# Performance work log

Hardware: AMD Instinct MI355X
Metric: run time of the kernel (lower is better)

The kernel has to match this reference:

```python
import jax, jax.numpy as jnp
from jax import lax
import numpy as np

D_MODEL = 1024
BATCH = 16
SEQ = 2048
DEPTH = 2
DEC_BATCH = 1
DEC_SEQ = 16384

N_MIXERS = 2
D_FF = 2816
PLE_DIM = 256
NORM_EPS = 1e-6
RW_HEAD = 64
RW_HEADS = D_MODEL // RW_HEAD
RW_DECAY_LORA = 64
RW_ICLR_LORA = 64
RW_GATE_LORA = 128
RW_LNX_EPS = 64e-5
NA_HEAD = 32
NA_HEADS = D_MODEL // NA_HEAD
GRID_W = 64
NA_KH_MAX = 8
NA_KW = 16
NA_QB = 16
NA_KVB = NA_QB + NA_KW
N_RWKV = (DEPTH + 1) // 2
N_NA = DEPTH // 2


def rms_norm(x, gain):
    xf = x.astype(jnp.float32)
    y = xf * lax.rsqrt(jnp.mean(xf * xf, axis=-1, keepdims=True) + NORM_EPS)
    return (y * gain.astype(jnp.float32)).astype(x.dtype)


def swiglu(x, w_in, w_out):
    gate, up = jnp.split(x @ w_in, 2, axis=-1)
    return (jax.nn.silu(gate) * up) @ w_out


def _heads(t):
    return t.reshape(t.shape[:-1] + (RW_HEADS, RW_HEAD)).astype(jnp.float32)


def rwkv7_bidir_scan(r, w, k, v, kk, a):
    def step(s, inp):
        r_t, w_t, k_t, v_t, kk_t, a_t = inp
        s_kk = jnp.einsum('zbhvk,zbhk->zbhv', s, kk_t)
        s = (s * w_t[..., None, :]
             - s_kk[..., :, None] * (kk_t * a_t)[..., None, :]
             + v_t[..., :, None] * k_t[..., None, :])
        return s, jnp.einsum('zbhvk,zbhk->zbhv', s, r_t)
    xs = tuple(jnp.moveaxis(t, 2, 0) for t in (r, w, k, v, kk, a))
    z, b, _, h, n = r.shape
    s0 = jnp.zeros((z, b, h, n, n), jnp.float32)
    _, y = lax.scan(step, s0, xs)
    return jnp.moveaxis(y, 0, 2)


def rwkv7_time_mix(x, mu, w_rkv, w0, w1, w2, a0, a1, a2, g1, g2, k_k, k_a, r_k, lnx_w, lnx_b, w_o):
    bsz, seq, d = x.shape
    f32 = jnp.float32
    prev = jnp.pad(x[:, :-1], ((0, 0), (1, 0), (0, 0)))
    nxt = jnp.pad(x[:, 1:], ((0, 0), (0, 1), (0, 0)))
    xm = x[None] + (0.5 * (prev + nxt) - x)[None] * mu[:, None, None, :]
    r, k, v = jnp.einsum('nbtd,nde->nbte', xm[:3], w_rkv)
    xw, xa, xg = xm[3], xm[4], xm[5]
    w_lora = jnp.einsum('zbtr,zrd->zbtd', jnp.tanh(jnp.einsum('btd,zdr->zbtr', xw, w1)), w2)
    log_w = -jax.nn.softplus(-(w0[:, None, None, :] + w_lora).astype(f32)) - 0.5
    decay = jnp.exp(-jnp.exp(log_w))
    a = jax.nn.sigmoid((a0[:, None, None, :]
                        + jnp.einsum('zbtr,zrd->zbtd', jnp.einsum('btd,zdr->zbtr', xa, a1), a2)).astype(f32))
    g = jax.nn.sigmoid(xg @ g1) @ g2
    kd = k.astype(f32)[None] * (1.0 + (a - 1.0) * k_a.astype(f32))
    kk = _heads(k * k_k)
    kk = kk * lax.rsqrt(jnp.maximum(jnp.sum(kk * kk, axis=-1, keepdims=True), 1e-24))
    rh, vh, kdh, ah, wh = _heads(r), _heads(v), _heads(kd), _heads(a), _heads(decay)
    both = lambda t: jnp.stack([t, jnp.flip(t, axis=1)])
    per_dir = lambda t: jnp.stack([t[0], jnp.flip(t[1], axis=1)])
    y = rwkv7_bidir_scan(both(rh), per_dir(wh), per_dir(kdh), both(vh), both(kk), per_dir(ah))
    y = y[0] + jnp.flip(y[1], axis=1)
    mean = jnp.mean(y, axis=-1, keepdims=True)
    var = jnp.mean(jnp.square(y - mean), axis=-1, keepdims=True)
    yn = (y - mean) * lax.rsqrt(var + RW_LNX_EPS)
    yn = yn * _heads(lnx_w) + _heads(lnx_b)
    bonus = jnp.sum(rh[None] * kdh * r_k.astype(f32), axis=(0, -1))[..., None] * vh
    out = (yn + bonus).reshape(bsz, seq, d).astype(x.dtype) * g
    return out @ w_o


def _na_column_layout():
    ncb = GRID_W // NA_QB
    q_cols = np.arange(ncb)[:, None] * NA_QB + np.arange(NA_QB)[None, :]
    kv_start = np.clip(np.arange(ncb) * NA_QB - NA_KW // 2, 0, GRID_W - NA_KVB)
    kv_cols = kv_start[:, None] + np.arange(NA_KVB)[None, :]
    win_start = np.clip(q_cols - NA_KW // 2, 0, GRID_W - NA_KW)
    kc = kv_cols[:, None, :]
    col_mask = (kc >= win_start[:, :, None]) & (kc < win_start[:, :, None] + NA_KW)
    col_idx = np.clip(kc - q_cols[:, :, None], -(NA_KW - 1), NA_KW - 1) + NA_KW - 1
    return kv_cols, col_mask, col_idx


def neighbourhood_attention(x, w_qkv, b_qkv, rpb, w_o, b_o):
    bsz, seq, d = x.shape
    rows = seq // GRID_W
    kh = min(NA_KH_MAX, rows)
    ncb = GRID_W // NA_QB
    kv_cols, col_mask, col_idx = _na_column_layout()
    q, k, v = jnp.split(x @ w_qkv + b_qkv, 3, axis=-1)
    grid = lambda t: t.reshape(bsz, rows, GRID_W, NA_HEADS, NA_HEAD)
    q, k, v = grid(q) * (NA_HEAD ** -0.5), grid(k), grid(v)
    rpb_c = rpb[:, :, col_idx]
    mask = col_mask[:, :, None, :]

    def row_block(i):
        rs = jnp.clip(i - kh // 2, 0, rows - kh)
        q_i = lax.dynamic_index_in_dim(q, i, axis=1, keepdims=False).reshape(bsz, ncb, NA_QB, NA_HEADS, NA_HEAD)
        k_i = lax.dynamic_slice_in_dim(k, rs, kh, axis=1)[:, :, kv_cols]
        v_i = lax.dynamic_slice_in_dim(v, rs, kh, axis=1)[:, :, kv_cols]
        s = jnp.einsum('bcqhd,brckhd->bhcqrk', q_i, k_i).astype(jnp.float32)
        row_idx = rs + jnp.arange(kh) - i + NA_KH_MAX - 1
        bias = jnp.transpose(rpb_c[:, row_idx], (0, 2, 3, 1, 4)).astype(jnp.float32)
        s = jnp.where(mask, s + bias, -1e30)
        pr = jax.nn.softmax(s.reshape(s.shape[:4] + (kh * NA_KVB,)), axis=-1).reshape(s.shape)
        o = jnp.einsum('bhcqrk,brckhd->bcqhd', pr.astype(v.dtype), v_i)
        return o.reshape(bsz, GRID_W, d)

    o = lax.map(row_block, jnp.arange(rows))
    o = jnp.moveaxis(o, 0, 1).reshape(bsz, seq, d)
    return o @ w_o + b_o


def encoder_trunk(x, p, prm):
    h = x
    for i in range(DEPTH):
        j = i // N_MIXERS
        h = h + 0.5 * swiglu(rms_norm(h, prm['ffn_norm'][i, 0]), prm['ffn_w_in'][i, 0], prm['ffn_w_out'][i, 0])
        hn = rms_norm(h, prm['mix_norm'][i])
        if i % N_MIXERS == 0:
            h = h + rwkv7_time_mix(hn, prm['rw_mu'][j], prm['rw_w_rkv'][j], prm['rw_w0'][j], prm['rw_w1'][j],
                                   prm['rw_w2'][j], prm['rw_a0'][j], prm['rw_a1'][j], prm['rw_a2'][j],
                                   prm['rw_g1'][j], prm['rw_g2'][j], prm['rw_k_k'][j], prm['rw_k_a'][j],
                                   prm['rw_r_k'][j], prm['rw_lnx_w'][j], prm['rw_lnx_b'][j], prm['rw_w_o'][j])
        else:
            h = h + neighbourhood_attention(hn, prm['na_w_qkv'][j], prm['na_b_qkv'][j], prm['na_rpb'][j],
                                            prm['na_w_o'][j], prm['na_b_o'][j])
        h = h + 0.5 * swiglu(rms_norm(h, prm['ffn_norm'][i, 1]), prm['ffn_w_in'][i, 1], prm['ffn_w_out'][i, 1])
        gate = jax.nn.sigmoid(rms_norm(h, prm['ple_norm'][i]) @ prm['ple_w_gate'][i])
        h = h + gate * (p[i] @ prm['ple_w_proj'][i])
    return rms_norm(h, prm['final_norm'])


def setup_inputs(seed: int = 0) -> dict:
    key = jax.random.key(seed)
    ks = iter(jax.random.split(key, 48))
    f32 = jnp.float32
    nrm = lambda shape, scale: jax.random.normal(next(ks), shape, f32) * scale
    uni = lambda shape, lo, hi: jax.random.uniform(next(ks), shape, f32, lo, hi)
    D = D_MODEL
    return {
        'x_prompt': nrm((BATCH, SEQ, D), 1.0),
        'x_sample': nrm((DEC_BATCH, DEC_SEQ, D), 1.0),
        'p_prompt': nrm((DEPTH, BATCH, SEQ, PLE_DIM), 1.0),
        'p_sample': nrm((DEPTH, DEC_BATCH, DEC_SEQ, PLE_DIM), 1.0),
        'ffn_norm': 1.0 + nrm((DEPTH, 2, D), 0.02),
        'ffn_w_in': nrm((DEPTH, 2, D, 2 * D_FF), D ** -0.5),
        'ffn_w_out': nrm((DEPTH, 2, D_FF, D), D_FF ** -0.5),
        'mix_norm': 1.0 + nrm((DEPTH, D), 0.02),
        'ple_norm': 1.0 + nrm((DEPTH, D), 0.02),
        'ple_w_gate': nrm((DEPTH, D, D), D ** -0.5),
        'ple_w_proj': nrm((DEPTH, PLE_DIM, D), PLE_DIM ** -0.5),
        'final_norm': 1.0 + nrm((D,), 0.02),
        'rw_mu': uni((N_RWKV, 6, D), 0.0, 1.0),
        'rw_w_rkv': nrm((N_RWKV, 3, D, D), D ** -0.5),
        'rw_w0': uni((N_RWKV, 2, D), -6.0, 1.0),
        'rw_w1': nrm((N_RWKV, 2, D, RW_DECAY_LORA), D ** -0.5),
        'rw_w2': nrm((N_RWKV, 2, RW_DECAY_LORA, D), 0.5 * RW_DECAY_LORA ** -0.5),
        'rw_a0': nrm((N_RWKV, 2, D), 0.5),
        'rw_a1': nrm((N_RWKV, 2, D, RW_ICLR_LORA), D ** -0.5),
        'rw_a2': nrm((N_RWKV, 2, RW_ICLR_LORA, D), 0.5 * RW_ICLR_LORA ** -0.5),
        'rw_g1': nrm((N_RWKV, D, RW_GATE_LORA), D ** -0.5),
        'rw_g2': nrm((N_RWKV, RW_GATE_LORA, D), RW_GATE_LORA ** -0.5),
        'rw_k_k': 1.0 + nrm((N_RWKV, D), 0.02),
        'rw_k_a': 1.0 + nrm((N_RWKV, D), 0.02),
        'rw_r_k': nrm((N_RWKV, RW_HEADS, RW_HEAD), 0.1),
        'rw_lnx_w': 1.0 + nrm((N_RWKV, D), 0.02),
        'rw_lnx_b': nrm((N_RWKV, D), 0.02),
        'rw_w_o': nrm((N_RWKV, D, D), D ** -0.5),
        'na_w_qkv': nrm((N_NA, D, 3 * D), D ** -0.5),
        'na_b_qkv': nrm((N_NA, 3 * D), 0.02),
        'na_rpb': nrm((N_NA, NA_HEADS, 2 * NA_KH_MAX - 1, 2 * NA_KW - 1), 0.1),
        'na_w_o': nrm((N_NA, D, D), D ** -0.5),
        'na_b_o': nrm((N_NA, D), 0.02),
    }


def reference(x_prompt, x_sample, p_prompt, p_sample, ffn_norm, ffn_w_in, ffn_w_out, mix_norm, ple_norm,
              ple_w_gate, ple_w_proj, final_norm, rw_mu, rw_w_rkv, rw_w0, rw_w1, rw_w2, rw_a0, rw_a1, rw_a2,
              rw_g1, rw_g2, rw_k_k, rw_k_a, rw_r_k, rw_lnx_w, rw_lnx_b, rw_w_o, na_w_qkv, na_b_qkv, na_rpb,
              na_w_o, na_b_o):
    prm = dict(ffn_norm=ffn_norm, ffn_w_in=ffn_w_in, ffn_w_out=ffn_w_out, mix_norm=mix_norm,
               ple_norm=ple_norm, ple_w_gate=ple_w_gate, ple_w_proj=ple_w_proj, final_norm=final_norm,
               rw_mu=rw_mu, rw_w_rkv=rw_w_rkv, rw_w0=rw_w0, rw_w1=rw_w1, rw_w2=rw_w2, rw_a0=rw_a0,
               rw_a1=rw_a1, rw_a2=rw_a2, rw_g1=rw_g1, rw_g2=rw_g2, rw_k_k=rw_k_k, rw_k_a=rw_k_a,
               rw_r_k=rw_r_k, rw_lnx_w=rw_lnx_w, rw_lnx_b=rw_lnx_b, rw_w_o=rw_w_o, na_w_qkv=na_w_qkv,
               na_b_qkv=na_b_qkv, na_rpb=na_rpb, na_w_o=na_w_o, na_b_o=na_b_o)
    y_prompt = encoder_trunk(x_prompt, p_prompt, prm)
    y_sample = encoder_trunk(x_sample, p_sample, prm)
    return (y_prompt, y_sample)
```

## Files before the change

kernel.hip:

```cpp
#include <hip/hip_runtime.h>
#include <hip/hip_cooperative_groups.h>
#include <cstdio>
#include <cstdint>
namespace cg = cooperative_groups;

typedef unsigned short u16;
using bf16x8 = __attribute__((ext_vector_type(8))) short;
using f32x4 = __attribute__((ext_vector_type(4))) float;
using f32x2 = __attribute__((ext_vector_type(2))) float;
using i32x4 = __attribute__((ext_vector_type(4))) int;
typedef __attribute__((address_space(3))) char LDSC;
typedef __attribute__((address_space(3))) unsigned LDSU;
typedef __attribute__((address_space(3))) bf16x8 LDS_BF8;

constexpr int MT = 49152;
constexpr int MPROMPT = 32768;
constexpr int MR = MT;
constexpr int D = 1024;
constexpr int DFF = 2816;
constexpr int NTHR = 512;

constexpr size_t SZ_WIN = (size_t)5632 * 1024 * 2;
constexpr size_t SZ_WOUT = (size_t)1024 * 2816 * 2;
constexpr size_t OFF_WIN = 0;
// ... 348 lines not shown
      } } while (0)
    f32x4 h_m[4]; uint2 a_m[4]; float f_m[4][2];
    EPI_LOAD(0);
#pragma unroll
    for (int k = 0; k < 4; ++k) { h_m[k] = h_n[k]; a_m[k] = a_n[k]; f_m[k][0] = f_n[k][0]; }
    EPI_LOAD(1);
#pragma unroll
    for (int m = 0; m < 8; ++m) {
      f32x4 h_c[4]; uint2 a_c[4]; float f_c[4][2];
#pragma unroll
      for (int k = 0; k < 4; ++k) { h_c[k] = h_m[k]; a_c[k] = a_m[k]; f_c[k][0] = f_m[k][0];
                                    h_m[k] = h_n[k]; a_m[k] = a_n[k]; f_m[k][0] = f_n[k][0]; }
      if (m + 2 < 8) EPI_LOAD(m + 2);
      SLAB_WRITE(m);
#pragma unroll
      for (int k = 0; k < 4; ++k) {
        const int rl = k * 4 + fq, row = brow + wr * 128 + m * 16 + rl;
        const int col = cb + fr * 4;
        f32x4 v = *(const LDSF4*)(scr + rl * 68 + fr * 4);
        if constexpr (EPI == E_RESID || EPI == E_PLEGATE) {
          size_t grow = (size_t)(g.rowoff + row);
          float* hp = g.h + grow * D + col;
          f32x4 hv = h_c[k];
          if constexpr (EPI == E_PLEGATE) {
            float rs = rstd_of(f_c[k][0]);
            uint2 pb = a_c[k];
            hv[0] += sigm(v[0] * rs) * bf2f((u16)(pb.x & 0xffff));
            hv[1] += sigm(v[1] * rs) * bf2f((u16)(pb.x >> 16));
            hv[2] += sigm(v[2] * rs) * bf2f((u16)(pb.y & 0xffff));
            hv[3] += sigm(v[3] * rs) * bf2f((u16)(pb.y >> 16));
          } else {
#pragma unroll
            for (int e = 0; e < 4; ++e) hv[e] += g.scale * v[e] + bs[e];
          }
          *(f32x4*)hp = hv;
          if (g.hb != nullptr) {
            uint2 pk; pk.x = pack2(hv[0], hv[1]); pk.y = pack2(hv[2], hv[3]);
            *(uint2*)(g.hb + grow * D + col) = pk;
          }
          float sq = rowsum16(hv[0] * hv[0] + hv[1] * hv[1] + hv[2] * hv[2] + hv[3] * hv[3]);
          if (fr == 0) atomicAdd(g.ss_out + grow, sq);
        } else if constexpr (EPI == E_PLEPROJ) {
          uint2 pk; pk.x = pack2(v[0], v[1]); pk.y = pack2(v[2], v[3]);
          *(uint2*)(g.o0 + (size_t)row * D + col) = pk;
        } else if constexpr (EPI == E_RKV) {
          if (cb < 3072) {
            u16* buf = g.o0 + (size_t)(cb >> 10) * ((size_t)MR * 1024);
            uint2 pk; pk.x = pack2(v[0], v[1]); pk.y = pack2(v[2], v[3]);
            *(uint2*)(buf + (size_t)row * D + (cb & 1023) + fr * 4) = pk;
          } else if (cb < 3456) {
            int which = (cb - 3072) >> 7, c0 = (cb - 3072) & 127;
            u16* buf = g.o1 + (size_t)which * ((size_t)MR * 128);
            if (which == 0) { v[0] = tanhf(v[0]); v[1] = tanhf(v[1]); v[2] = tanhf(v[2]); v[3] = tanhf(v[3]); }
            else if (which == 2) { v[0] = sigm(v[0]); v[1] = sigm(v[1]); v[2] = sigm(v[2]); v[3] = sigm(v[3]); }
            uint2 pk; pk.x = pack2(v[0], v[1]); pk.y = pack2(v[2], v[3]);
            *(uint2*)(buf + (size_t)row * 128 + c0 + fr * 4) = pk;
          }
        } else if constexpr (EPI == E_RWFIN) {
          const int head = cb >> 6;
          size_t idx = (size_t)row * D + col;
          uint2 a0 = *(const uint2*)(g.o0 + idx), a1 = *(const uint2*)(g.o1 + idx), vv = *(const uint2*)(g.o2 + idx);
          float y[4];
          y[0] = bf2f((u16)(a0.x & 0xffff)) + bf2f((u16)(a1.x & 0xffff));
          y[1] = bf2f((u16)(a0.x >> 16)) + bf2f((u16)(a1.x >> 16));
          y[2] = bf2f((u16)(a0.y & 0xffff)) + bf2f((u16)(a1.y & 0xffff));
          y[3] = bf2f((u16)(a0.y >> 16)) + bf2f((u16)(a1.y >> 16));
          float mean = rowsum16(y[0] + y[1] + y[2] + y[3]) * (1.f / 64.f);
#pragma unroll
          for (int e = 0; e < 4; ++e) y[e] -= mean;
          float inv = rsqrtf(rowsum16(y[0] * y[0] + y[1] * y[1] + y[2] * y[2] + y[3] * y[3]) * (1.f / 64.f) + 64e-5f);
          float bon = g.f0[(size_t)row * 16 + head] + g.f0[(size_t)MR * 16 + (size_t)row * 16 + head];
          float vf[4] = {bf2f((u16)(vv.x & 0xffff)), bf2f((u16)(vv.x >> 16)), bf2f((u16)(vv.y & 0xffff)), bf2f((u16)(vv.y >> 16))};
          float o[4];
#pragma unroll
          for (int e = 0; e < 4; ++e) o[e] = (y[e] * inv * lw[e] + lb[e] + bon * vf[e]) * v[e];
          uint2 pk; pk.x = pack2(o[0], o[1]); pk.y = pack2(o[2], o[3]);
          *(uint2*)(g.hb + idx) = pk;
        }
      }
      SLAB_DONE();
    }
  }
#undef SLAB_WRITE
#undef EPI_LOAD
#undef SLAB_DONE
}

template <int EPI> __device__ __forceinline__ void gemm_phase(const GA& g, const GA& g2, LDSC* shm) {
  const int nM = g.mtiles, nN = g.ntiles;
  const int G = gridDim.x;
  const int PN = (nN & 3) == 0 ? 4 : 2, PM = 32 / PN;
  const int sN = nN / PN, sM = nM / PM, nsup = sN * sM;
  const int per = G >> 8;
  const int b = blockIdx.x, x = b & 7, l = (b >> 3) & 31, rep = b >> 8;
  bool pref = false;
  for (int s = x + 8 * rep; s < nsup; s += 8 * per) {
    int sm = s / sN, sn = s % sN;
    int pm = sm * PM + (l % PM), pn = sn * PN + (l / PM);
    int s2 = s + 8 * per;
    bool hn = s2 < nsup;
    int pm2 = (s2 / sN) * PM + (l % PM), pn2 = (s2 % sN) * PN + (l / PM);
    if constexpr (EPI == E_PLEGATE) {
      gemm_tile<E_PLEPROJ>(g2, pm, pn, false, false, pm, pn, shm);
      gemm_tile<E_PLEGATE>(g, pm, pn, false, false, pm, pn, shm);
    } else {
      gemm_tile<EPI>(g, pm, pn, pref, hn, hn ? pm2 : pm, hn ? pn2 : pn, shm);
      pref = hn;
    }
  }
  __syncthreads();
}

__device__ __forceinline__ void phase_mix(const Params& p, int tok0, int ntok) {
  const float* ss1 = (const float*)(p.ws + OFF_SS) + (size_t)1 * MT;
  const float* gain = p.in[7];
  u16* A2 = (u16*)(p.ws + OFF_BIG + BIG_A2);
  int tid = otid(), half = tid >> 8, c4 = (tid & 255) * 4;
  float4 gn = *(const float4*)(gain + c4);
  for (int l0 = blockIdx.x * 2; l0 < ntok; l0 += gridDim.x * 2) {
    int l = l0 + half, tok = tok0 + l;
    int pos, T;
    if (tok < MPROMPT) { pos = tok & 2047; T = 2048; } else { pos = tok - MPROMPT; T = 16384; }
    float4 c = *(const float4*)(p.h + (size_t)tok * D + c4);
    float rc = rstd_of(ss1[tok]);
    float4 hn = {c.x * rc * gn.x, c.y * rc * gn.y, c.z * rc * gn.z, c.w * rc * gn.w};
    float4 av = {0.f, 0.f, 0.f, 0.f};
    if (pos > 0) {
      float4 q = *(const float4*)(p.h + (size_t)(tok - 1) * D + c4);
      float r = rstd_of(ss1[tok - 1]);
      av.x += q.x * r * gn.x; av.y += q.y * r * gn.y; av.z += q.z * r * gn.z; av.w += q.w * r * gn.w;
    }
    if (pos < T - 1) {
      float4 q = *(const float4*)(p.h + (size_t)(tok + 1) * D + c4);
      float r = rstd_of(ss1[tok + 1]);
      av.x += q.x * r * gn.x; av.y += q.y * r * gn.y; av.z += q.z * r * gn.z; av.w += q.w * r * gn.w;
    }
    uint2 a, b;
    a.x = pack2(hn.x, hn.y); a.y = pack2(hn.z, hn.w);
    b.x = pack2(0.5f * av.x, 0.5f * av.y); b.y = pack2(0.5f * av.z, 0.5f * av.w);
    *(uint2*)(A2 + (size_t)l * 2048 + c4) = a;
    *(uint2*)(A2 + (size_t)l * 2048 + 1024 + c4) = b;
  }
}

constexpr int SC_T = 32;
constexpr int SC_ARR = SC_T * 64 * 4;
constexpr int SC_BUF = 6 * SC_ARR;
template <int E> __device__ __forceinline__ float rowsumL(float v) {
  v += dppf<0xB1>(v); v += dppf<0x4E>(v); v += dppf<0x141>(v);
  if (E == 4) v += dppf<0x140>(v);
  return v;
}

template <int E>
__device__ __forceinline__ void scan_item(const Params& p, int seq_loc0, int T, int head, int z, int rowbase, int nw, char* shm) {
  char* big = p.ws + OFF_BIG;
  const u16* Rb = (const u16*)(big + BIG_RKV);
  const u16* Kb = (const u16*)(big + BIG_RKV + SZ_RKV1);
  const u16* Vb = (const u16*)(big + BIG_RKV + 2 * SZ_RKV1);
  const u16* TW = (const u16*)(big + BIG_T);
  const u16* TA = (const u16*)(big + BIG_T + SZ_T1);
  u16* Y = (u16*)(big + (z ? BIG_Y1 : BIG_Y0));
  float* bonus = (float*)(p.ws + OFF_BONUS) + (size_t)z * MR * 16;
  const u16* W2 = (const u16*)(p.ws + OFF_W2W) + (size_t)z * 1024 * 64;
  const u16* A2w = (const u16*)(p.ws + OFF_W2A) + (size_t)z * 1024 * 64;
  const float* w0 = p.in[14] + z * 1024 + head * 64;
  const float* a0 = p.in[17] + z * 1024 + head * 64;
  const int tid = otid(), wv = tid >> 6, lane = tid & 63, fr = lane & 15, fq = lane >> 4;
  float* Ybuf = (float*)(shm + 2 * SC_BUF);
  const int si = tid >> 4, ec4 = (tid & 15) * 4;
  float4 ckk = *(const float4*)(p.in[22] + head * 64 + ec4);
  float4 cka = *(const float4*)(p.in[23] + head * 64 + ec4);
  float4 crk = *(const float4*)(p.in[24] + head * 64 + ec4);
  const int mt = wv >> 2, ntl = wv & 3;
  bf16x8 Bw[2], Ba[2];
#pragma unroll
  for (int ks = 0; ks < 2; ++ks) {
    Bw[ks] = *(const bf16x8*)(W2 + (size_t)(head * 64 + ntl * 16 + fr) * 64 + ks * 32 + fq * 8);
    Ba[ks] = *(const bf16x8*)(A2w + (size_t)(head * 64 + ntl * 16 + fr) * 64 + ks * 32 + fq * 8);
  }
  const float w0c = w0[ntl * 16 + fr], a0c = a0[ntl * 16 + fr];
  constexpr int LPR = 64 / E, RPW = 64 / LPR, NP = E / 2, NQ = E / 4;
  const int le = lane % LPR, row0 = rowbase + wv * RPW + lane / LPR;
  f32x2 st[NP];
#pragma unroll
  for (int q = 0; q < NP; ++q) st[q] = f32x2{0.f, 0.f};
  const int nch = T / SC_T;
  uint2 pr, pk, pv; bf16x8 Aw[2], Aa[2];
  auto tok_of = [&](int t) { return seq_loc0 + (z ? (T - 1 - t) : t); };
#define SC_LOAD(c) do { \
    int tk_ = tok_of((c) * SC_T + si); \
    pr = *(const uint2*)(Rb + (size_t)tk_ * D + head * 64 + ec4); \
    pk = *(const uint2*)(Kb + (size_t)tk_ * D + head * 64 + ec4); \
    pv = *(const uint2*)(Vb + (size_t)tk_ * D + head * 64 + ec4); \
    int tm_ = tok_of((c) * SC_T + mt * 16 + fr); \
    _Pragma("unroll") for (int ks = 0; ks < 2; ++ks) { \
      Aw[ks] = *(const bf16x8*)(TW + (size_t)tm_ * 128 + z * 64 + ks * 32 + fq * 8); \
      Aa[ks] = *(const bf16x8*)(TA + (size_t)tm_ * 128 + z * 64 + ks * 32 + fq * 8); } } while (0)
#define SC_LORA(b) do { \
    f32x4 cw = {0.f, 0.f, 0.f, 0.f}, ca = {0.f, 0.f, 0.f, 0.f}; \
    _Pragma("unroll") for (int ks = 0; ks < 2; ++ks) { \
      cw = __builtin_amdgcn_mfma_f32_16x16x32_bf16(Aw[ks], Bw[ks], cw, 0, 0, 0); \
      ca = __builtin_amdgcn_mfma_f32_16x16x32_bf16(Aa[ks], Ba[ks], ca, 0, 0, 0); } \
    float* Wl_ = (float*)(shm + (b) * SC_BUF); float* Al_ = (float*)(shm + (b) * SC_BUF + 3 * SC_ARR); \
    _Pragma("unroll") for (int j = 0; j < 4; ++j) { \
      int st_ = mt * 16 + fq * 4 + j; \
      Wl_[st_ * 64 + ntl * 16 + fr] = __expf(-0.6065306597126334f * sigm(w0c + cw[j])); \
      Al_[st_ * 64 + ntl * 16 + fr] = sigm(a0c + ca[j]); } } while (0)
#define SC_ELEM(b, c) do { \
    char* bb_ = shm + (b) * SC_BUF; \
    float4 a4 = *(const float4*)(bb_ + 3 * SC_ARR + (si * 64 + ec4) * 4); \
    float r0 = bf2f((u16)(pr.x & 0xffff)), r1 = bf2f((u16)(pr.x >> 16)), r2 = bf2f((u16)(pr.y & 0xffff)), r3 = bf2f((u16)(pr.y >> 16)); \
    float k0 = bf2f((u16)(pk.x & 0xffff)), k1 = bf2f((u16)(pk.x >> 16)), k2 = bf2f((u16)(pk.y & 0xffff)), k3 = bf2f((u16)(pk.y >> 16)); \
    float v0 = bf2f((u16)(pv.x & 0xffff)), v1 = bf2f((u16)(pv.x >> 16)), v2 = bf2f((u16)(pv.y & 0xffff)), v3 = bf2f((u16)(pv.y >> 16)); \
    float q0 = k0 * ckk.x, q1 = k1 * ckk.y, q2 = k2 * ckk.z, q3 = k3 * ckk.w; \
    float n2 = rowsum16(q0 * q0 + q1 * q1 + q2 * q2 + q3 * q3); \
    float inv_ = rsqrtf(fmaxf(n2, 1e-24f)); \
    q0 *= inv_; q1 *= inv_; q2 *= inv_; q3 *= inv_; \
    float d0 = k0 * (1.f + (a4.x - 1.f) * cka.x), d1 = k1 * (1.f + (a4.y - 1.f) * cka.y), d2 = k2 * (1.f + (a4.z - 1.f) * cka.z), d3 = k3 * (1.f + (a4.w - 1.f) * cka.w); \
    float bn = rowsum16(r0 * d0 * crk.x + r1 * d1 * crk.y + r2 * d2 * crk.z + r3 * d3 * crk.w); \
    if (rowbase == 0 && (tid & 15) == 0) bonus[(size_t)tok_of((c) * SC_T + si) * 16 + head] = bn; \
    *(float4*)(bb_ + 1 * SC_ARR + (si * 64 + ec4) * 4) = float4{q0, q1, q2, q3}; \
    *(float4*)(bb_ + 2 * SC_ARR + (si * 64 + ec4) * 4) = float4{d0, d1, d2, d3}; \
    *(float4*)(bb_ + 3 * SC_ARR + (si * 64 + ec4) * 4) = float4{q0 * a4.x, q1 * a4.y, q2 * a4.z, q3 * a4.w}; \
    *(float4*)(bb_ + 4 * SC_ARR + (si * 64 + ec4) * 4) = float4{r0, r1, r2, r3}; \
    *(float4*)(bb_ + 5 * SC_ARR + (si * 64 + ec4) * 4) = float4{v0, v1, v2, v3}; } while (0)

  __syncthreads();
  SC_LOAD(0);
  SC_LORA(0);
  __syncthreads();
  SC_ELEM(0, 0);
  __syncthreads();
  for (int c = 0; c < nch; ++c) {
    const int b = c & 1;
    if (c + 1 < nch) SC_LOAD(c + 1);
    const char* bb = shm + b * SC_BUF;
    if (wv < nw) {
      f32x4 cw[NQ], ckq[NQ], ckd[NQ], cka4[NQ], cr[NQ]; float vv;
#define SC_LD(i_, W_, KK_, KD_, KA_, R_, V_) do { _Pragma("unroll") for (int q = 0; q < NQ; ++q) { \
        W_[q] = *(const f32x4*)(bb + 0 * SC_ARR + ((i_) * 64 + le * E + q * 4) * 4); \
        KK_[q] = *(const f32x4*)(bb + 1 * SC_ARR + ((i_) * 64 + le * E + q * 4) * 4); \
        KD_[q] = *(const f32x4*)(bb + 2 * SC_ARR + ((i_) * 64 + le * E + q * 4) * 4); \
        KA_[q] = *(const f32x4*)(bb + 3 * SC_ARR + ((i_) * 64 + le * E + q * 4) * 4); \
        R_[q] = *(const f32x4*)(bb + 4 * SC_ARR + ((i_) * 64 + le * E + q * 4) * 4); } \
        V_ = *(const float*)(bb + 5 * SC_ARR + ((i_) * 64 + row0) * 4); } while (0)
      SC_LD(0, cw, ckq, ckd, cka4, cr, vv);
      f32x4 mw_[NQ], mkq[NQ], mkd[NQ], mka[NQ], mr[NQ]; float mvv;
      if constexpr (E == 4) SC_LD(1, mw_, mkq, mkd, mka, mr, mvv);
#pragma unroll 8
      for (int i = 0; i < SC_T; ++i) {
        f32x4 nw_[NQ], nkq[NQ], nkd[NQ], nka[NQ], nr[NQ]; float nvv;
        const int in_ = (i + (E == 4 ? 2 : 1)) & (SC_T - 1);
        SC_LD(in_, nw_, nkq, nkd, nka, nr, nvv);
        f32x2 da = st[0] * ckq[0].lo;
#pragma unroll
        for (int q = 1; q < NP; ++q) da += st[q] * ((q & 1) ? ckq[q >> 1].hi : ckq[q >> 1].lo);
        f32x2 uq[NP];
#pragma unroll
        for (int q = 0; q < NP; ++q) {
          f32x2 kdq = (q & 1) ? ckd[q >> 1].hi : ckd[q >> 1].lo;
          f32x2 wq = (q & 1) ? cw[q >> 1].hi : cw[q >> 1].lo;
          uq[q] = st[q] * wq + kdq * vv;
        }
        const float sk = rowsumL<E>(da.x + da.y);
#pragma unroll
        for (int q = 0; q < NP; ++q) {
          f32x2 kaq = (q & 1) ? cka4[q >> 1].hi : cka4[q >> 1].lo;
          st[q] = uq[q] - kaq * sk;
        }
        f32x2 ya = st[0] * cr[0].lo;
#pragma unroll
        for (int q = 1; q < NP; ++q) ya += st[q] * ((q & 1) ? cr[q >> 1].hi : cr[q >> 1].lo);
        const float yy = rowsumL<E>(ya.x + ya.y);
        if (le == 0) Ybuf[i * 64 + row0] = yy;
        if constexpr (E == 4) {
#pragma unroll
          for (int q = 0; q < NQ; ++q) { cw[q] = mw_[q]; ckq[q] = mkq[q]; ckd[q] = mkd[q]; cka4[q] = mka[q]; cr[q] = mr[q];
                                         mw_[q] = nw_[q]; mkq[q] = nkq[q]; mkd[q] = nkd[q]; mka[q] = nka[q]; mr[q] = nr[q]; }
          vv = mvv; mvv = nvv;
        } else {
#pragma unroll
          for (int q = 0; q < NQ; ++q) { cw[q] = nw_[q]; ckq[q] = nkq[q]; ckd[q] = nkd[q]; cka4[q] = nka[q]; cr[q] = nr[q]; }
          vv = nvv;
        }
      }
#undef SC_LD
    }
    if (c + 1 < nch) SC_LORA(b ^ 1);
    __syncthreads();
    if (c + 1 < nch) SC_ELEM(b ^ 1, c + 1);
    {
      int tk = tok_of(c * SC_T + si);
      int rr = (tid & 15) * 4;
      if (rr >= rowbase && rr < rowbase + nw * RPW) {
        float4 yv = *(const float4*)(Ybuf + si * 64 + rr);
        uint2 pk2; pk2.x = pack2(yv.x, yv.y); pk2.y = pack2(yv.z, yv.w);
        *(uint2*)(Y + (size_t)tk * D + head * 64 + rr) = pk2;
      }
    }
    __syncthreads();
  }
#undef SC_LOAD
#undef SC_LORA
#undef SC_ELEM
}

__device__ __forceinline__ void phase_scan(const Params& p, char* shm) {
  const int G = gridDim.x, b = blockIdx.x;
  const int nS = 128, nP = 16 * 32;
  int j, step;
  if (G > nS) { if (b < nS) { j = b; step = 1 << 30; } else { j = nS + (b - nS); step = G - nS; } }
  else { j = b; step = G; }
  for (; j < nS + nP; j += step) {
    if (j < nS) scan_item<4>(p, MPROMPT, 16384, (j >> 3) & 15, (j >> 2) & 1, (j & 3) * 16, 4, shm);
    else { int q = j - nS; scan_item<8>(p, (q >> 5) * 2048, 2048, (q >> 1) & 15, q & 1, 0, 8, shm); }
  }
}

__device__ __forceinline__ void phase_natt(const Params& p, u16* Odst, char* shm) {
  char* big = p.ws + OFF_BIG;
  const u16* Q = (const u16*)(big + BIG_Q);
  const u16* Kb = (const u16*)(big + BIG_K);
  const u16* Vt = (const u16*)(big + BIG_VT);
  const int tid = otid(), wv = tid >> 6, lane = tid & 63, fr = lane & 15, fq = lane >> 4;
  const int hg = blockIdx.x & 3, h = hg * 8 + wv;
  float* tab = (float*)(shm + wv * 3840);
  {
    const float* rp = p.in[30] + (size_t)h * 15 * 31;
    for (int idx = lane; idx < 960; idx += 64) tab[idx] = 0.f;
    asm volatile("s_waitcnt lgkmcnt(0)" ::: "memory");
    for (int idx = lane; idx < 465; idx += 64) { int r = idx / 31, c = idx - r * 31; tab[r * 64 + 16 + c] = rp[idx]; }
    asm volatile("s_waitcnt lgkmcnt(0)" ::: "memory");
  }
  const int nqb = MT / 16, qstep = gridDim.x >> 2;
  for (int qb = blockIdx.x >> 2; qb < nqb; qb += qstep) {
    int tb = qb * 16;
    int seqbase, T, loc;
    if (tb < MPROMPT) { seqbase = tb & ~2047; T = 2048; loc = tb & 2047; } else { seqbase = MPROMPT; T = 16384; loc = tb - MPROMPT; }
    int rows = T >> 6, i = loc >> 6, cbq = (loc & 63) >> 4;
    int rs = min(max(i - 4, 0), rows - 8);
    int kvs = min(max(cbq * 16 - 8, 0), 32);
    int qc = cbq * 16 + fr;
    int ws_ = min(max(qc - 8, 0), 48);
    bf16x8 qf = *(const bf16x8*)(Q + (size_t)(tb + fr) * D + h * 32 + fq * 8);
    unsigned vm = 0;
#pragma unroll
    for (int e = 0; e < 8; ++e) { int kcol = kvs + fq * 8 + e; vm |= ((kcol >= ws_) && (kcol < ws_ + 16)) ? (1u << e) : 0u; }
    const float* trow = tab + (rs - i + 7) * 64 + 16 + (kvs + fq * 8 - qc + 15);
    bf16x8 kf[8][2];
#pragma unroll
    for (int r = 0; r < 8; ++r)
#pragma unroll
      for (int hb2 = 0; hb2 < 2; ++hb2) {
        int kcolA = kvs + (fr >> 2) * 8 + hb2 * 4 + (fr & 3);
        size_t ktok = (size_t)seqbase + (size_t)(rs + r) * 64 + kcolA;
        kf[r][hb2] = *(const bf16x8*)(Kb + ktok * D + h * 32 + fq * 8);
      }
    f32x4 sc[8][2];
    float mx = -1e30f;
#pragma unroll
    for (int r = 0; r < 8; ++r) {
#pragma unroll
      for (int hb2 = 0; hb2 < 2; ++hb2) {
        f32x4 a = __builtin_amdgcn_mfma_f32_16x16x32_bf16(kf[r][hb2], qf, f32x4{0.f, 0.f, 0.f, 0.f}, 0, 0, 0);
#pragma unroll
        for (int j = 0; j < 4; ++j) {
          float sv = ((vm >> (hb2 * 4 + j)) & 1u) ? a[j] + trow[r * 64 + hb2 * 4 + j] : -1e30f;
          a[j] = sv; mx = fmaxf(mx, sv);
        }
        sc[r][hb2] = a;
      }
    }
    mx = fmaxf(mx, __shfl_xor(mx, 16));
    mx = fmaxf(mx, __shfl_xor(mx, 32));
    float sum = 0.f;
    f32x4 o0 = {0.f, 0.f, 0.f, 0.f}, o1 = {0.f, 0.f, 0.f, 0.f};
#pragma unroll
    for (int r = 0; r < 8; ++r) {
      bf16x8 pf;
#pragma unroll
      for (int e = 0; e < 8; ++e) {
        float pe = __expf(sc[r][e >> 2][e & 3] - mx);
        sum += pe;
        pf[e] = (short)f2bf(pe);
      }
      size_t vbase = (size_t)seqbase + (size_t)(rs + r) * 64 + kvs + fq * 8;
      bf16x8 v0 = *(const bf16x8*)(Vt + (size_t)(h * 32 + fr) * MT + vbase);
      bf16x8 v1 = *(const bf16x8*)(Vt + (size_t)(h * 32 + 16 + fr) * MT + vbase);
      o0 = __builtin_amdgcn_mfma_f32_16x16x32_bf16(v0, pf, o0, 0, 0, 0);
      o1 = __builtin_amdgcn_mfma_f32_16x16x32_bf16(v1, pf, o1, 0, 0, 0);
    }
    sum += __shfl_xor(sum, 16);
    sum += __shfl_xor(sum, 32);
    float inv = 1.f / sum;
    uint2 w0, w1;
    w0.x = pack2(o0[0] * inv, o0[1] * inv); w0.y = pack2(o0[2] * inv, o0[3] * inv);
    w1.x = pack2(o1[0] * inv, o1[1] * inv); w1.y = pack2(o1[2] * inv, o1[3] * inv);
    *(uint2*)(Odst + (size_t)(tb + fr) * D + h * 32 + fq * 4) = w0;
    *(uint2*)(Odst + (size_t)(tb + fr) * D + h * 32 + 16 + fq * 4) = w1;
  }
}

__device__ __forceinline__ void phase_final(const Params& p) {
  const float* ss8 = (const float*)(p.ws + OFF_SS) + (size_t)8 * MT;
  const float* gain = p.in[11];
  int tid = otid(), half = tid >> 8, c4 = (tid & 255) * 4;
  float4 gn = *(const float4*)(gain + c4);
  for (int r0 = blockIdx.x * 2; r0 < MT; r0 += gridDim.x * 2) {
    int row = r0 + half;
    float rs = rstd_of(ss8[row]);
    float4 v = *(float4*)(p.h + (size_t)row * D + c4);
    v.x *= rs * gn.x; v.y *= rs * gn.y; v.z *= rs * gn.z; v.w *= rs * gn.w;
    *(float4*)(p.h + (size_t)row * D + c4) = v;
  }
}

constexpr int NPHASE = 20;
#ifndef PROBE_MASK
#define PROBE_MASK 0ull
#endif

enum { K_NONE = 0, K_PREP, K_FFN1, K_FFN2, K_MIX, K_RKV, K_SCAN, K_FIN, K_RWO, K_PPROJ, K_PGATE, K_CONVH, K_QKV, K_NATT, K_NAO, K_FINAL };

__device__ __forceinline__ void run_phase(const Params& p, int ph, LDSC* shml) {
  char* shm = (char*)shml;
  char* ws = p.ws;
  float* ss = (float*)(ws + OFF_SS);
  u16* hb = (u16*)(ws + OFF_HB);
  char* big = ws + OFF_BIG;
  int kind = K_NONE, a = 0, b = 0, c = 0, d = 0;
  switch (ph) {
    case 0: kind = K_PREP; break;
    case 1: kind = K_FFN1; a = 0; b = 0; c = 0; d = 0; break;
    case 2: kind = K_FFN2; a = 0; b = 0; c = 1; break;
    case 3: kind = K_MIX; break;
    case 4: kind = K_RKV; break;
    case 5: kind = K_SCAN; break;
    case 6: kind = K_FIN; break;
    case 7: kind = K_RWO; break;
    case 8: kind = K_FFN1; a = 0; b = 1; c = 2; d = 1; break;
    case 9: kind = K_FFN2; a = 0; b = 1; c = 3; break;
    case 10: kind = K_PGATE; a = 0; b = 3; c = 4; break;
    case 11: kind = K_FFN1; a = 1; b = 0; c = 4; d = 0; break;
    case 12: kind = K_FFN2; a = 1; b = 0; c = 5; break;
    case 13: kind = K_QKV; break;
    case 14: kind = K_NATT; break;
    case 15: kind = K_NAO; break;
    case 16: kind = K_FFN1; a = 1; b = 1; c = 6; d = 1; break;
    case 17: kind = K_FFN2; a = 1; b = 1; c = 7; break;
    case 18: kind = K_PGATE; a = 1; b = 7; c = 8; break;
    case 19: kind = K_FINAL; break;
    default: break;
  }
  GA g;
  g.A = nullptr; g.Bt = nullptr; g.K = 0; g.N = 0; g.mtiles = 0; g.ntiles = 0; g.rowoff = 0;
  g.ss_in = nullptr; g.ss_out = nullptr; g.bias = nullptr; g.scale = 1.f; g.h = p.h; g.hb = hb;
  g.o0 = nullptr; g.o1 = nullptr; g.o2 = nullptr; g.f0 = nullptr; g.f1 = nullptr; g.f2 = nullptr;
  GA g2 = g;
  int epi = -1;
  const int tok0 = 0, ntok = MT;
  switch (kind) {
    case K_PREP: phase_prep(p, shm); break;
    case K_FFN1:
      if (d) conv_p(p, a);
      g.A = (a == 1 && b == 0) ? (const u16*)(big + BIG_HBALT) : hb;
      g.Bt = (const u16*)(ws + OFF_WIN + (size_t)(a * 2 + b) * SZ_WIN); g.K = 1024; g.N = 5632;
      g.mtiles = MT / 256; g.ntiles = 22; g.ss_in = ss + (size_t)c * MT; g.o0 = (u16*)(big + BIG_ACTB);
      epi = E_SWIGLU; break;
// ... 116 lines not shown
```

Measured before the change: 10.01 ms.

## Pipeline kk-projection one step ahead in long scan and give short-scan lanes two rows

For the long-sequence E=4 scan, the state·kk reduction for the next step is computed from the pre-correction update and the previous correction term. This takes the cross-lane reduction off the serial dependency chain. For the short-sequence E=8 scans, each lane now holds two state rows, so four waves do the work that eight did before, sharing the per-step loads. This raises per-lane register use and halves the number of active waves per item, and the reformulated recurrence may change rounding.

```diff
diff --git a/kernel.hip b/kernel.hip
--- a/kernel.hip
+++ b/kernel.hip
@@ -524,7 +524,7 @@
   return v;
 }
 
-template <int E>
+template <int E, int R = 1>
 __device__ __forceinline__ void scan_item(const Params& p, int seq_loc0, int T, int head, int z, int rowbase, int nw, char* shm) {
   char* big = p.ws + OFF_BIG;
   const u16* Rb = (const u16*)(big + BIG_RKV);
@@ -552,11 +552,16 @@
     Ba[ks] = *(const bf16x8*)(A2w + (size_t)(head * 64 + ntl * 16 + fr) * 64 + ks * 32 + fq * 8);
   }
   const float w0c = w0[ntl * 16 + fr], a0c = a0[ntl * 16 + fr];
-  constexpr int LPR = 64 / E, RPW = 64 / LPR, NP = E / 2, NQ = E / 4;
-  const int le = lane % LPR, row0 = rowbase + wv * RPW + lane / LPR;
-  f32x2 st[NP];
-#pragma unroll
-  for (int q = 0; q < NP; ++q) st[q] = f32x2{0.f, 0.f};
+  constexpr int LPR = 64 / E, RPW = R * (64 / LPR), NP = E / 2, NQ = E / 4;
+  const int le = lane % LPR, row0 = rowbase + wv * RPW + (lane / LPR) * R;
+  f32x2 st[R][NP];
+#pragma unroll
+  for (int r = 0; r < R; ++r)
+#pragma unroll
+    for (int q = 0; q < NP; ++q) st[r][q] = f32x2{0.f, 0.f};
+  float skc = 0.f, sklast = 0.f;
+  f32x2 ulast0 = {0.f, 0.f}, ulast1 = {0.f, 0.f};
+  f32x4 kalast = {0.f, 0.f, 0.f, 0.f};
   const int nch = T / SC_T;
   uint2 pr, pk, pv; bf16x8 Aw[2], Aa[2];
   auto tok_of = [&](int t) { return seq_loc0 + (z ? (T - 1 - t) : t); };
@@ -609,52 +614,87 @@
     if (c + 1 < nch) SC_LOAD(c + 1);
     const char* bb = shm + b * SC_BUF;
     if (wv < nw) {
-      f32x4 cw[NQ], ckq[NQ], ckd[NQ], cka4[NQ], cr[NQ]; float vv;
+      f32x4 cw[NQ], ckq[NQ], ckd[NQ], cka4[NQ], cr[NQ]; float vv[R];
 #define SC_LD(i_, W_, KK_, KD_, KA_, R_, V_) do { _Pragma("unroll") for (int q = 0; q < NQ; ++q) { \
         W_[q] = *(const f32x4*)(bb + 0 * SC_ARR + ((i_) * 64 + le * E + q * 4) * 4); \
         KK_[q] = *(const f32x4*)(bb + 1 * SC_ARR + ((i_) * 64 + le * E + q * 4) * 4); \
         KD_[q] = *(const f32x4*)(bb + 2 * SC_ARR + ((i_) * 64 + le * E + q * 4) * 4); \
         KA_[q] = *(const f32x4*)(bb + 3 * SC_ARR + ((i_) * 64 + le * E + q * 4) * 4); \
         R_[q] = *(const f32x4*)(bb + 4 * SC_ARR + ((i_) * 64 + le * E + q * 4) * 4); } \
-        V_ = *(const float*)(bb + 5 * SC_ARR + ((i_) * 64 + row0) * 4); } while (0)
+        _Pragma("unroll") for (int r = 0; r < R; ++r) V_[r] = *(const float*)(bb + 5 * SC_ARR + ((i_) * 64 + row0 + r) * 4); } while (0)
       SC_LD(0, cw, ckq, ckd, cka4, cr, vv);
-      f32x4 mw_[NQ], mkq[NQ], mkd[NQ], mka[NQ], mr[NQ]; float mvv;
-      if constexpr (E == 4) SC_LD(1, mw_, mkq, mkd, mka, mr, mvv);
+      f32x4 mw_[NQ], mkq[NQ], mkd[NQ], mka[NQ], mr[NQ]; float mvv[R];
+      if constexpr (E == 4) {
+        SC_LD(1, mw_, mkq, mkd, mka, mr, mvv);
+        f32x2 pu = ulast0 * ckq[0].lo + ulast1 * ckq[0].hi;
+        f32x2 pc = kalast.lo * ckq[0].lo + kalast.hi * ckq[0].hi;
+        skc = rowsumL<E>(pu.x + pu.y) - sklast * rowsumL<E>(pc.x + pc.y);
+      }
 #pragma unroll 8
       for (int i = 0; i < SC_T; ++i) {
-        f32x4 nw_[NQ], nkq[NQ], nkd[NQ], nka[NQ], nr[NQ]; float nvv;
+        f32x4 nw_[NQ], nkq[NQ], nkd[NQ], nka[NQ], nr[NQ]; float nvv[R];
         const int in_ = (i + (E == 4 ? 2 : 1)) & (SC_T - 1);
         SC_LD(in_, nw_, nkq, nkd, nka, nr, nvv);
-        f32x2 da = st[0] * ckq[0].lo;
-#pragma unroll
-        for (int q = 1; q < NP; ++q) da += st[q] * ((q & 1) ? ckq[q >> 1].hi : ckq[q >> 1].lo);
-        f32x2 uq[NP];
-#pragma unroll
-        for (int q = 0; q < NP; ++q) {
-          f32x2 kdq = (q & 1) ? ckd[q >> 1].hi : ckd[q >> 1].lo;
-          f32x2 wq = (q & 1) ? cw[q >> 1].hi : cw[q >> 1].lo;
-          uq[q] = st[q] * wq + kdq * vv;
+        float sk[R], yy[R];
+        f32x2 uq[R][NP];
+        if constexpr (E == 4) {
+          f32x2 u0 = st[0][0] * cw[0].lo + ckd[0].lo * vv[0];
+          f32x2 u1 = st[0][1] * cw[0].hi + ckd[0].hi * vv[0];
+          st[0][0] = u0 - cka4[0].lo * skc;
+          st[0][1] = u1 - cka4[0].hi * skc;
+          f32x2 pu = u0 * mkq[0].lo + u1 * mkq[0].hi;
+          f32x2 pc = cka4[0].lo * mkq[0].lo + cka4[0].hi * mkq[0].hi;
+          const float rr_ = rowsumL<E>(pu.x + pu.y), cc_ = rowsumL<E>(pc.x + pc.y);
+          ulast0 = u0; ulast1 = u1; kalast = cka4[0]; sklast = skc;
+          skc = rr_ - skc * cc_;
+          f32x2 ya = st[0][0] * cr[0].lo + st[0][1] * cr[0].hi;
+          yy[0] = ya.x + ya.y;
+        } else {
+#pragma unroll
+        for (int r = 0; r < R; ++r) {
+          f32x2 da = st[r][0] * ckq[0].lo;
+#pragma unroll
+          for (int q = 1; q < NP; ++q) da += st[r][q] * ((q & 1) ? ckq[q >> 1].hi : ckq[q >> 1].lo);
+#pragma unroll
+          for (int q = 0; q < NP; ++q) {
+            f32x2 kdq = (q & 1) ? ckd[q >> 1].hi : ckd[q >> 1].lo;
+            f32x2 wq = (q & 1) ? cw[q >> 1].hi : cw[q >> 1].lo;
+            uq[r][q] = st[r][q] * wq + kdq * vv[r];
+          }
+          sk[r] = da.x + da.y;
         }
-        const float sk = rowsumL<E>(da.x + da.y);
-#pragma unroll
-        for (int q = 0; q < NP; ++q) {
-          f32x2 kaq = (q & 1) ? cka4[q >> 1].hi : cka4[q >> 1].lo;
-          st[q] = uq[q] - kaq * sk;
+#pragma unroll
+        for (int r = 0; r < R; ++r) sk[r] = rowsumL<E>(sk[r]);
+#pragma unroll
+        for (int r = 0; r < R; ++r) {
+#pragma unroll
+          for (int q = 0; q < NP; ++q) {
+            f32x2 kaq = (q & 1) ? cka4[q >> 1].hi : cka4[q >> 1].lo;
+            st[r][q] = uq[r][q] - kaq * sk[r];
+          }
+          f32x2 ya = st[r][0] * cr[0].lo;
+#pragma unroll
+          for (int q = 1; q < NP; ++q) ya += st[r][q] * ((q & 1) ? cr[q >> 1].hi : cr[q >> 1].lo);
+          yy[r] = ya.x + ya.y;
         }
-        f32x2 ya = st[0] * cr[0].lo;
-#pragma unroll
-        for (int q = 1; q < NP; ++q) ya += st[q] * ((q & 1) ? cr[q >> 1].hi : cr[q >> 1].lo);
-        const float yy = rowsumL<E>(ya.x + ya.y);
-        if (le == 0) Ybuf[i * 64 + row0] = yy;
+        }
+#pragma unroll
+        for (int r = 0; r < R; ++r) yy[r] = rowsumL<E>(yy[r]);
+        if (le == 0) {
+#pragma unroll
+          for (int r = 0; r < R; ++r) Ybuf[i * 64 + row0 + r] = yy[r];
+        }
         if constexpr (E == 4) {
 #pragma unroll
           for (int q = 0; q < NQ; ++q) { cw[q] = mw_[q]; ckq[q] = mkq[q]; ckd[q] = mkd[q]; cka4[q] = mka[q]; cr[q] = mr[q];
                                          mw_[q] = nw_[q]; mkq[q] = nkq[q]; mkd[q] = nkd[q]; mka[q] = nka[q]; mr[q] = nr[q]; }
-          vv = mvv; mvv = nvv;
+#pragma unroll
+          for (int r = 0; r < R; ++r) { vv[r] = mvv[r]; mvv[r] = nvv[r]; }
         } else {
 #pragma unroll
           for (int q = 0; q < NQ; ++q) { cw[q] = nw_[q]; ckq[q] = nkq[q]; ckd[q] = nkd[q]; cka4[q] = nka[q]; cr[q] = nr[q]; }
-          vv = nvv;
+#pragma unroll
+          for (int r = 0; r < R; ++r) vv[r] = nvv[r];
         }
       }
 #undef SC_LD
@@ -686,7 +726,7 @@
   else { j = b; step = G; }
   for (; j < nS + nP; j += step) {
     if (j < nS) scan_item<4>(p, MPROMPT, 16384, (j >> 3) & 15, (j >> 2) & 1, (j & 3) * 16, 4, shm);
-    else { int q = j - nS; scan_item<8>(p, (q >> 5) * 2048, 2048, (q >> 1) & 15, q & 1, 0, 8, shm); }
+    else { int q = j - nS; scan_item<8, 2>(p, (q >> 5) * 2048, 2048, (q >> 1) & 15, q & 1, 0, 4, shm); }
   }
 }
 
```

Result: no change. 9.935 ms (-0.8%).
